# Performance work log

Measured on AMD Instinct MI355X. Metric: run time of the kernel, lower is better.

## Reference

```python
"""Hybrid decoder trunk: 4 interleaved layers (MLA, RWKV-7, MLA, RWKV-7), each a single SiLU-gated mixer sub-layer with a 4-head memory cross-attention head group.

Inputs:  x (BATCH, SEQ, D_MODEL) float32, mem (BATCH, 256, D_MODEL) float32,
         positions (BATCH, SEQ) int32 plus per-layer parameters.
Output:  (BATCH, SEQ, D_MODEL) float32, after the final RMSNorm.
"""
import jax
import jax.numpy as jnp
from jax import lax

D_MODEL = 1024
BATCH = 4
SEQ = 8192
DEPTH = 4

N_MEM = 256
X_HEADS = 4
X_HEAD_DIM = 128
X_WIDTH = X_HEADS * X_HEAD_DIM
MLA_HEADS = 12
QK_NOPE = 128
QK_ROPE = 64
V_HEAD = 128
Q_LORA = 384
KV_LORA = 256
ROPE_THETA = 10000.0
MIX_WIDTH = MLA_HEADS * V_HEAD
INNER = MIX_WIDTH + X_WIDTH
RWKV_HEAD = 64
RWKV_HEADS = MIX_WIDTH // RWKV_HEAD
DECAY_LORA = 64
ICLR_LORA = 64
GN_EPS = 64e-5
NORM_EPS = 1e-6
Q_BLOCK = 128
N_MIXERS = 2
N_MLA = (DEPTH + 1) // 2
N_RWKV = DEPTH // 2
MLA_IN = Q_LORA + KV_LORA + QK_ROPE + X_WIDTH + INNER
RWKV_SHIFT = 3 * MIX_WIDTH + DECAY_LORA + ICLR_LORA
RWKV_IN = RWKV_SHIFT + X_WIDTH + INNER


def split_cols(u, sizes):
    out, start = [], 0
    for n in sizes:
        out.append(u[..., start:start + n])
        start += n
    return out


def rmsnorm(x, g):
    xf = x.astype(jnp.float32)
    y = xf * lax.rsqrt(jnp.mean(xf * xf, axis=-1, keepdims=True) + NORM_EPS)
    return (y * g.astype(jnp.float32)).astype(x.dtype)


def rope_tables(positions):
    inv_freq = ROPE_THETA ** (-jnp.arange(0, QK_ROPE, 2, dtype=jnp.float32) / QK_ROPE)
    ang = positions.astype(jnp.float32)[..., None] * inv_freq
    return jnp.cos(ang), jnp.sin(ang)


def apply_rope(x, cos, sin):
    cos = cos.astype(x.dtype)
    sin = sin.astype(x.dtype)
    x1, x2 = x[..., 0::2], x[..., 1::2]
    return jnp.stack([x1 * cos - x2 * sin, x1 * sin + x2 * cos], axis=-1).reshape(x.shape)


def causal_block_attention(q_nope, q_rope, k_nope, k_rope, v):
    B, S, H, _ = q_nope.shape
    n_blocks = S // Q_BLOCK
    scale = (QK_NOPE + QK_ROPE) ** -0.5
    key_idx = jnp.arange(S)

    def to_blocks(t):
        return jnp.moveaxis(t.reshape(B, n_blocks, Q_BLOCK, *t.shape[2:]), 1, 0)

    def one_block(args):
        qn, qr, blk = args
        s = (jnp.einsum('bqhd,bkhd->bhqk', qn, k_nope)
             + jnp.einsum('bqhr,bkr->bhqk', qr, k_rope)).astype(jnp.float32) * scale
        q_idx = blk * Q_BLOCK + jnp.arange(Q_BLOCK)
        s = jnp.where(key_idx[None, :] <= q_idx[:, None], s, -jnp.inf)
        p = jax.nn.softmax(s, axis=-1).astype(v.dtype)
        return jnp.einsum('bhqk,bkhd->bqhd', p, v)

    out = lax.map(one_block, (to_blocks(q_nope), to_blocks(q_rope), jnp.arange(n_blocks)))
    return jnp.moveaxis(out, 0, 1).reshape(B, S, H * V_HEAD)


def mla_mixer(c_q, c_kv, k_rope_raw, cos, sin, q_norm_g, kv_norm_g, w_uq, w_ukv):
    B, S, _ = c_q.shape
    q = (rmsnorm(c_q, q_norm_g) @ w_uq).reshape(B, S, MLA_HEADS, QK_NOPE + QK_ROPE)
    q_nope = q[..., :QK_NOPE]
    q_rope = apply_rope(q[..., QK_NOPE:], cos[:, :, None, :], sin[:, :, None, :])
    kv = (rmsnorm(c_kv, kv_norm_g) @ w_ukv).reshape(B, S, MLA_HEADS, QK_NOPE + V_HEAD)
    k_nope, v = kv[..., :QK_NOPE], kv[..., QK_NOPE:]
    k_rope = apply_rope(k_rope_raw, cos, sin)
    return causal_block_attention(q_nope, q_rope, k_nope, k_rope, v)


def rwkv7_scan(r, w, k, v, kk, a):
    B, S, H, N = r.shape

    def step(state, inp):
        r_t, w_t, k_t, v_t, kk_t, a_t = inp
        sa = jnp.einsum('bhvk,bhk->bhv', state, -kk_t)
        state = (state * w_t[:, :, None, :]
                 + sa[..., None] * (kk_t * a_t)[:, :, None, :]
                 + v_t[..., None] * k_t[:, :, None, :])
        return state, jnp.einsum('bhvk,bhk->bhv', state, r_t)

    xs = tuple(jnp.moveaxis(t, 1, 0) for t in (r, w, k, v, kk, a))
    _, y = lax.scan(step, jnp.zeros((B, H, N, N), jnp.float32), xs)
    return jnp.moveaxis(y, 0, 1)


def rwkv7_mixer(u_shift, mu, w0, w2, a0, a2, k_k, k_a, r_k, gn_w, gn_b):
    B, S, _ = u_shift.shape
    f32 = jnp.float32
    u = u_shift.astype(f32)
    u_prev = jnp.pad(u[:, :-1], ((0, 0), (1, 0), (0, 0)))
    u = u + (u_prev - u) * mu.astype(f32)
    r, k, v, wd, ad = split_cols(u, (MIX_WIDTH, MIX_WIDTH, MIX_WIDTH, DECAY_LORA, ICLR_LORA))
    w = -jax.nn.softplus(-(w0.astype(f32) + jnp.tanh(wd) @ w2.astype(f32))) - 0.5
    decay = jnp.exp(-jnp.exp(w))
    a = jax.nn.sigmoid(a0.astype(f32) + ad @ a2.astype(f32))

    def heads(t):
        return t.reshape(B, S, RWKV_HEADS, RWKV_HEAD)

    kk = heads(k * k_k.astype(f32))
    kk = kk / jnp.maximum(jnp.linalg.norm(kk, axis=-1, keepdims=True), 1e-12)
    k = k * (1.0 + (a - 1.0) * k_a.astype(f32))
    r, decay, k, v, a = heads(r), heads(decay), heads(k), heads(v), heads(a)
    y = rwkv7_scan(r, decay, k, v, kk, a)
    mean = jnp.mean(y, axis=-1, keepdims=True)
    var = jnp.mean(jnp.square(y - mean), axis=-1, keepdims=True)
    y = (y - mean) * lax.rsqrt(var + GN_EPS)
    y = y * gn_w.astype(f32).reshape(RWKV_HEADS, RWKV_HEAD) + gn_b.astype(f32).reshape(RWKV_HEADS, RWKV_HEAD)
    bonus = jnp.sum(r * k * r_k.astype(f32).reshape(RWKV_HEADS, RWKV_HEAD), axis=-1, keepdims=True) * v
    return (y + bonus).reshape(B, S, MIX_WIDTH).astype(u_shift.dtype)


def memory_attention(q, mem_k, mem_v):
    B, S = q.shape[:2]
    s = jnp.einsum('bshd,bmhd->bhsm', q, mem_k).astype(jnp.float32) * X_HEAD_DIM ** -0.5
    p = jax.nn.softmax(s, axis=-1).astype(mem_v.dtype)
    return jnp.einsum('bhsm,bmhd->bshd', p, mem_v).reshape(B, S, X_WIDTH)


def setup_inputs(seed: int = 0) -> dict:
    key = jax.random.key(seed)
    ks = iter(jax.random.split(key, 32))

    def nrm(shape, scale):
        return scale * jax.random.normal(next(ks), shape, jnp.float32)

    def gain(shape):
        return 1.0 + nrm(shape, 0.02)

    def unif(shape, lo, hi):
        return jax.random.uniform(next(ks), shape, jnp.float32, lo, hi)

    x = nrm((BATCH, SEQ, D_MODEL), 1.0)
    mem = nrm((BATCH, N_MEM, D_MODEL), 1.0)
    offset = jax.random.randint(next(ks), (BATCH, 1), 0, 4096, dtype=jnp.int32)
    positions = (offset + jnp.arange(SEQ, dtype=jnp.int32)[None, :]).astype(jnp.int32)
    return {
        'x': x,
        'mem': mem,
        'positions': positions,
        'norm_g': gain((DEPTH, D_MODEL)),
        'mem_norm_g': gain((DEPTH, D_MODEL)),
        'w_mem_kv': nrm((DEPTH, D_MODEL, 2 * X_WIDTH), D_MODEL ** -0.5),
        'w_in_mla': nrm((N_MLA, D_MODEL, MLA_IN), D_MODEL ** -0.5),
        'mla_q_norm_g': gain((N_MLA, Q_LORA)),
        'mla_kv_norm_g': gain((N_MLA, KV_LORA)),
        'mla_w_uq': nrm((N_MLA, Q_LORA, MLA_HEADS * (QK_NOPE + QK_ROPE)), Q_LORA ** -0.5),
        'mla_w_ukv': nrm((N_MLA, KV_LORA, MLA_HEADS * (QK_NOPE + V_HEAD)), KV_LORA ** -0.5),
        'w_in_rwkv': nrm((N_RWKV, D_MODEL, RWKV_IN), D_MODEL ** -0.5),
        'rwkv_mu': unif((N_RWKV, RWKV_SHIFT), 0.0, 1.0),
        'rwkv_w0': unif((N_RWKV, MIX_WIDTH), -6.0, -1.0),
        'rwkv_w2': nrm((N_RWKV, DECAY_LORA, MIX_WIDTH), 0.1 * DECAY_LORA ** -0.5),
        'rwkv_a0': nrm((N_RWKV, MIX_WIDTH), 0.1),
        'rwkv_a2': nrm((N_RWKV, ICLR_LORA, MIX_WIDTH), 0.1 * ICLR_LORA ** -0.5),
        'rwkv_k_k': 0.85 + nrm((N_RWKV, MIX_WIDTH), 0.02),
        'rwkv_k_a': gain((N_RWKV, MIX_WIDTH)),
        'rwkv_r_k': nrm((N_RWKV, MIX_WIDTH), 0.1),
        'rwkv_gn_w': gain((N_RWKV, MIX_WIDTH)),
        'rwkv_gn_b': nrm((N_RWKV, MIX_WIDTH), 0.02),
        'w_out': nrm((DEPTH, INNER, D_MODEL), INNER ** -0.5),
        'final_g': gain((D_MODEL,)),
    }


def reference(x, mem, positions, norm_g, mem_norm_g, w_mem_kv, w_in_mla, mla_q_norm_g,
              mla_kv_norm_g, mla_w_uq, mla_w_ukv, w_in_rwkv, rwkv_mu, rwkv_w0, rwkv_w2,
              rwkv_a0, rwkv_a2, rwkv_k_k, rwkv_k_a, rwkv_r_k, rwkv_gn_w, rwkv_gn_b,
              w_out, final_g):
    B, S, _ = x.shape
    M = mem.shape[1]
    cos, sin = rope_tables(positions)
    for i in range(DEPTH):
        h = rmsnorm(x, norm_g[i])
        m = rmsnorm(mem, mem_norm_g[i])
        mem_k, mem_v = split_cols(m @ w_mem_kv[i], (X_WIDTH, X_WIDTH))
        mem_k = mem_k.reshape(B, M, X_HEADS, X_HEAD_DIM)
        mem_v = mem_v.reshape(B, M, X_HEADS, X_HEAD_DIM)
        j = i // N_MIXERS
        if i % N_MIXERS == 0:
            u = h @ w_in_mla[j]
            c_q, c_kv, k_rope_raw, q_mem, gate = split_cols(
                u, (Q_LORA, KV_LORA, QK_ROPE, X_WIDTH, INNER))
            mix = mla_mixer(c_q, c_kv, k_rope_raw, cos, sin, mla_q_norm_g[j],
                            mla_kv_norm_g[j], mla_w_uq[j], mla_w_ukv[j])
        else:
            u = h @ w_in_rwkv[j]
            u_shift, q_mem, gate = split_cols(u, (RWKV_SHIFT, X_WIDTH, INNER))
            mix = rwkv7_mixer(u_shift, rwkv_mu[j], rwkv_w0[j], rwkv_w2[j], rwkv_a0[j],
                              rwkv_a2[j], rwkv_k_k[j], rwkv_k_a[j], rwkv_r_k[j],
                              rwkv_gn_w[j], rwkv_gn_b[j])
        mem_out = memory_attention(q_mem.reshape(B, S, X_HEADS, X_HEAD_DIM), mem_k, mem_v)
        y = jnp.concatenate([mix, mem_out], axis=-1) * jax.nn.silu(gate)
        x = x + y @ w_out[i]
    return rmsnorm(x, final_g)
```

## Files before the change

### kernel.hip

```cpp
#include <hip/hip_runtime.h>
#include <hip/hip_cooperative_groups.h>
#include <cstdio>
#include <cstring>
namespace cg = cooperative_groups;

#define PROBE_MASK 0
#define EXTRA_SYNCS 0
#define HYP1 0
#define HYP2 0
#define HYP3 0
#define HYP4 0
#define HYP5 0
#ifndef MULTI_LAUNCH
#define MULTI_LAUNCH 0
#endif

#define DI __device__ __forceinline__
typedef unsigned short u16;
typedef __attribute__((ext_vector_type(8))) short bf16x8;
typedef __attribute__((ext_vector_type(16))) float f32x16;
typedef __attribute__((ext_vector_type(2))) __bf16 bf2_t;
typedef __attribute__((ext_vector_type(2))) float f2_t;
typedef __attribute__((ext_vector_type(4))) unsigned u32x4;
typedef __attribute__((ext_vector_type(2))) unsigned u32x2;
#define MFMA32(a, b, c) __builtin_amdgcn_mfma_f32_32x32x16_bf16((a), (b), (c), 0, 0, 0)

constexpr int SEQ = 8192, TC = 16384;
constexpr int LDU_M = 3264, LDU_R = 7296;
constexpr int M_CQ = 0, M_CKV = 384, M_KR = 640, M_QM = 704, M_GATE = 1216;
constexpr int R_R = 0, R_K = 1536, R_V = 3072, R_WD = 4608, R_AD = 4672, R_QM = 4736, R_GATE = 5248;
constexpr int SHIFTW = 4736;

constexpr size_t OFF_WT_MEMKV = 0;
constexpr size_t OFF_WT_INMLA = OFF_WT_MEMKV + 4ull * 1024 * 1024 * 2;
constexpr size_t OFF_WT_UQ    = OFF_WT_INMLA + 2ull * 3328 * 1024 * 2;
constexpr size_t OFF_WT_UKV   = OFF_WT_UQ + 2ull * 2304 * 384 * 2;
constexpr size_t OFF_WT_INRW  = OFF_WT_UKV + 2ull * 3072 * 256 * 2;
constexpr size_t OFF_WT_OUT   = OFF_WT_INRW + 2ull * 7296 * 1024 * 2;
constexpr size_t OFF_MEMH     = OFF_WT_OUT + 4ull * 1024 * 2048 * 2;
constexpr size_t OFF_MEMK     = OFF_MEMH + 4ull * 1024 * 1024 * 2;
constexpr size_t OFF_MEMVT    = OFF_MEMK + 4ull * 4 * 4 * 256 * 128 * 2;
constexpr size_t OFF_COS      = OFF_MEMVT + 4ull * 4 * 4 * 256 * 128 * 2;
constexpr size_t OFF_SIN      = OFF_COS + 32768ull * 32 * 4;
constexpr size_t OFF_CNT      = OFF_SIN + 32768ull * 32 * 4;
constexpr size_t OFF_BAR      = OFF_CNT + 4096;
constexpr size_t OFF_STATE    = OFF_BAR + 256;
constexpr size_t OFF_BND      = OFF_STATE + 96ull * 4096 * 4;
constexpr size_t OFF_H        = OFF_BND + 4ull * 4736 * 2 + 128;
constexpr size_t OFF_R        = OFF_H + 16384ull * 1024 * 2;
constexpr size_t OFF_U        = OFF_R;
constexpr size_t OFF_Q        = OFF_R + 16384ull * 3264 * 2;
constexpr size_t OFF_K        = OFF_Q + 2ull * 12 * 8192 * 192 * 2;
constexpr size_t OFF_VT       = OFF_K + 2ull * 12 * 8192 * 192 * 2;
constexpr size_t OFF_YR       = OFF_R + 16384ull * 7296 * 2;
constexpr size_t OFF_BV       = OFF_YR + 16384ull * 1536 * 2;
constexpr size_t OFF_ST       = OFF_BV + 16384ull * 1536 * 2;
constexpr size_t OFF_BS       = OFF_ST + 16384ull * 24 * 4 * 4;
constexpr size_t WS_NEED      = OFF_BS + 16384ull * 24 * 4;

constexpr int SMEM_BYTES = 110592;

struct Params {
  const float *x, *mem; const int* pos;
  const float *norm_g, *mem_norm_g, *w_mem_kv, *w_in_mla, *q_norm_g, *kv_norm_g, *w_uq, *w_ukv, *w_in_rwkv;
  const float *mu, *w0, *w2, *a0, *a2, *k_k, *k_a, *r_k, *gn_w, *gn_b, *w_out, *final_g;
// ... 81 lines not shown
    if (ukv) { const int hd = drow >> 8, dd = drow & 255; drow = (dd < 128) ? (hd * 128 + dd) : (1536 + hd * 128 + dd - 128); }
    transpose_tile(src + (size_t)m * K * N, dst + (size_t)m * dstr, K, N, tk, tn, drow, tile);
  }
  for (int i = bid * 256 + tid; i < 2 * 64 * 1024 / 8; i += G * 256) {
    int m = i / (64 * 1024 / 8), r = i - m * (64 * 1024 / 8);
    uint4 z; z.x = z.y = z.z = z.w = 0u;
    *(uint4*)((u16*)(ws + OFF_WT_INMLA) + (size_t)m * 3328 * 1024 + 3264ull * 1024 + (size_t)r * 8) = z;
  }
  float* cs = (float*)(ws + OFF_COS); float* sn = (float*)(ws + OFF_SIN);
  for (int i = bid * 256 + tid; i < 32768 * 32; i += G * 256) {
    int tk = i >> 5, pi = i & 31;
    float inv_freq = (float)exp2(-(double)(2 * pi) / 64.0 * 13.287712379549449);
    float ang = (float)p.pos[tk] * inv_freq;
    double rev = (double)ang * 0.15915494309189535;
    float fr = (float)(rev - rint(rev));
    cs[i] = __builtin_amdgcn_cosf(fr); sn[i] = __builtin_amdgcn_sinf(fr);
  }
  const int w = tid >> 6, lane = tid & 63;
  for (int row = bid * 4 + w; row < 4096; row += G * 4) {
    int L = row >> 10, m = row & 1023;
    rms_row_bf16(p.mem + (size_t)m * 1024, p.mem_norm_g + L * 1024, (u16*)(ws + OFF_MEMH) + (size_t)row * 1024, lane);
  }
}

DI void phase_norm(const Params& p, int L, int c) {
  const int tid = otid(), w = tid >> 6, lane = tid & 63;
  const bool rw = L & 1;
  const float* xs = (L == 0) ? p.x : p.out;
  u16* H = (u16*)(p.ws + OFF_H);
  for (int lr = blockIdx.x * 4 + w; lr < TC; lr += gridDim.x * 4) {
    int gt = gtok(rw, c, lr);
    rms_row_bf16(xs + (size_t)gt * 1024, p.norm_g + L * 1024, H + (size_t)lr * 1024, lane);
  }
}

DI void phase_final_norm(const Params& p, bool dry) {
  const int tid = otid(), w = tid >> 6, lane = tid & 63;
  for (int row = blockIdx.x * 4 + w; row < 32768; row += gridDim.x * 4) {
    float* xr = p.out + (size_t)row * 1024;
    float4 v[4]; float ss = 0.f;
#pragma unroll
    for (int i = 0; i < 4; ++i) { v[i] = *(const float4*)(xr + i * 256 + lane * 4); ss += v[i].x * v[i].x + v[i].y * v[i].y + v[i].z * v[i].z + v[i].w * v[i].w; }
    ss = wave_sum(ss);
    float rs = rsqrtf(ss * (1.f / 1024.f) + 1e-6f);
#pragma unroll
    for (int i = 0; i < 4; ++i) {
      float4 gg = *(const float4*)(p.final_g + i * 256 + lane * 4);
      float4 o; o.x = v[i].x * rs * gg.x; o.y = v[i].y * rs * gg.y; o.z = v[i].z * rs * gg.z; o.w = v[i].w * rs * gg.w;
      if (!dry) *(float4*)(xr + i * 256 + lane * 4) = o;
    }
  }
}

template <int TJ, bool SWAP, class Epi>
DI void gemm_phase(const u16* __restrict__ A, size_t strideAz, int lda, const u16* __restrict__ Bt, size_t strideBz, int ldb,
                   int Z, int Mt, int Nt, int GM, int K, char* smem, const Epi& epi, int vt) {
  constexpr int BN = 64 * TJ;
  constexpr int NB = BN / 32;
  const int tid = otid(), w = tid >> 6, lane = tid & 63, r = lane & 31, h = lane >> 5;
  const int wm = w >> 1, wn = w & 1;
  u16* As = (u16*)smem;
  u16* Bs = As + 2 * 256 * 72;
  const int G = gridDim.x, per = Mt * Nt, total = Z * per;
  const int lrow = tid >> 3, lcc = (tid & 7) * 8;
  const int nk = K >> 6;
  unsigned aoff[8], boff[NB];
#pragma unroll
  for (int i = 0; i < 8; ++i) aoff[i] = (unsigned)((lrow + 32 * i) * lda + lcc);
#pragma unroll
  for (int i = 0; i < NB; ++i) boff[i] = (unsigned)((lrow + 32 * i) * ldb + lcc);
  const int lds_st = lrow * 72 + lcc;
  for (int base = 0; base < total; base += G) {
    const int q = base + vt;
    if (q >= total) continue;
    const int z = q / per, qq = q - z * per;
    const int grp = qq / (GM * Nt), within = qq - grp * GM * Nt;
    const int mt = grp * GM + (within % GM), nt = within / GM;
    const u16* Ag = A + z * strideAz + (size_t)(mt * 256) * lda;
    const u16* Bg = Bt + z * strideBz + (size_t)(nt * BN) * ldb;
    u32x4 ra[8], rb[NB];
    f32x16 acc[4][TJ];
#pragma unroll
    for (int i = 0; i < 4; ++i)
#pragma unroll
      for (int j = 0; j < TJ; ++j)
#pragma unroll
        for (int e = 0; e < 16; ++e) acc[i][j][e] = 0.f;
    __syncthreads();
#pragma unroll
    for (int i = 0; i < 8; ++i) ra[i] = *(const u32x4*)(Ag + aoff[i]);
#pragma unroll
    for (int i = 0; i < NB; ++i) rb[i] = *(const u32x4*)(Bg + boff[i]);
#pragma unroll
    for (int i = 0; i < 8; ++i) *(u32x4*)(As + lds_st + (32 * i) * 72) = ra[i];
#pragma unroll
    for (int i = 0; i < NB; ++i) *(u32x4*)(Bs + lds_st + (32 * i) * 72) = rb[i];
#pragma unroll
    for (int i = 0; i < 8; ++i) ra[i] = *(const u32x4*)(Ag + 64 + aoff[i]);
#pragma unroll
    for (int i = 0; i < NB; ++i) rb[i] = *(const u32x4*)(Bg + 64 + boff[i]);
    __syncthreads();
    for (int kt2 = 0; kt2 < nk; kt2 += 2) {
#pragma unroll
      for (int u = 0; u < 2; ++u) {
        const int kt = kt2 + u;
        const u16* as = As + u * 256 * 72 + (128 * wm + r) * 72 + 8 * h;
        const u16* bs = Bs + u * BN * 72 + (32 * TJ * wn + r) * 72 + 8 * h;
        bf16x8 af[2][4], bfr[2][TJ];
#pragma unroll
        for (int i = 0; i < 4; ++i) af[0][i] = *(const bf16x8*)(as + (32 * i) * 72);
#pragma unroll
        for (int j = 0; j < TJ; ++j) bfr[0][j] = *(const bf16x8*)(bs + (32 * j) * 72);
#pragma unroll
        for (int ks = 0; ks < 4; ++ks) {
          if (ks < 3) {
#pragma unroll
            for (int i = 0; i < 4; ++i) af[(ks + 1) & 1][i] = *(const bf16x8*)(as + (32 * i) * 72 + 16 * (ks + 1));
#pragma unroll
            for (int j = 0; j < TJ; ++j) bfr[(ks + 1) & 1][j] = *(const bf16x8*)(bs + (32 * j) * 72 + 16 * (ks + 1));
          }
          __builtin_amdgcn_sched_barrier(0);
#pragma unroll
          for (int i = 0; i < 4; ++i)
#pragma unroll
            for (int j = 0; j < TJ; ++j)
              acc[i][j] = SWAP ? MFMA32(bfr[ks & 1][j], af[ks & 1][i], acc[i][j]) : MFMA32(af[ks & 1][i], bfr[ks & 1][j], acc[i][j]);
          if (ks == 0 && kt + 1 < nk) {
            u16* ad = As + (u ^ 1) * 256 * 72 + lds_st; u16* bd = Bs + (u ^ 1) * BN * 72 + lds_st;
#pragma unroll
            for (int i = 0; i < 8; ++i) *(u32x4*)(ad + (32 * i) * 72) = ra[i];
#pragma unroll
            for (int i = 0; i < NB; ++i) *(u32x4*)(bd + (32 * i) * 72) = rb[i];
#pragma unroll
            for (int i = 0; i < 6; ++i) { __builtin_amdgcn_sched_group_barrier(0x008, 1, 0); __builtin_amdgcn_sched_group_barrier(0x200, 2, 0); }
          }
          if (ks == 1 && kt + 2 < nk) {
            const u16* ag = Ag + (kt + 2) * 64; const u16* bg = Bg + (kt + 2) * 64;
#pragma unroll
            for (int i = 0; i < 8; ++i) ra[i] = *(const u32x4*)(ag + aoff[i]);
#pragma unroll
            for (int i = 0; i < NB; ++i) rb[i] = *(const u32x4*)(bg + boff[i]);
#pragma unroll
            for (int i = 0; i < 6; ++i) { __builtin_amdgcn_sched_group_barrier(0x008, 1, 0); __builtin_amdgcn_sched_group_barrier(0x020, 2, 0); }
          }
          __builtin_amdgcn_sched_barrier(0);
        }
        __syncthreads();
      }
    }
#pragma unroll
    for (int i = 0; i < 4; ++i)
#pragma unroll
      for (int j = 0; j < TJ; ++j) {
        if (SWAP) epi(z, mt * 256 + 128 * wm + 32 * i + r, nt * BN + 32 * TJ * wn + 32 * j, h, acc[i][j]);
        else epi(z, mt * 256 + 128 * wm + 32 * i, nt * BN + 32 * TJ * wn + 32 * j + r, h, acc[i][j]);
      }
  }
}

struct EpiStoreBf16 {
  u16* C; int ldc; int ncols; bool dry;
  DI void operator()(int z, int row, int colbase, int h, const f32x16& a) const {
    if (dry) return;
#pragma unroll
    for (int g = 0; g < 4; ++g) {
      const int col = colbase + 8 * g + 4 * h;
      if (col < ncols) {
        u32x2 pk = {pack2(a[4 * g], a[4 * g + 1]), pack2(a[4 * g + 2], a[4 * g + 3])};
        *(u32x2*)(C + (size_t)row * ldc + col) = pk;
      }
    }
  }
};
struct EpiResid {
  const float* xin; float* xout; bool rw; int c; bool dry;
  DI void operator()(int z, int row, int colbase, int h, const f32x16& a) const {
    if (dry) return;
    const size_t o = (size_t)gtok(rw, c, row) * 1024 + colbase + 4 * h;
#pragma unroll
    for (int g = 0; g < 4; ++g) {
      float4 v = *(const float4*)(xin + o + 8 * g);
      v.x += a[4 * g]; v.y += a[4 * g + 1]; v.z += a[4 * g + 2]; v.w += a[4 * g + 3];
      *(float4*)(xout + o + 8 * g) = v;
    }
  }
};
struct EpiUQ {
  u16* Q; const float* cs; const float* sn; int c; bool dry;
  DI void operator()(int z, int row, int colbase, int h, const f32x16& a) const {
    if (dry) return;
    const int head = colbase / 192, db = colbase - head * 192;
    const int lb = row >> 13, s = row & 8191;
    u16* qp = Q + ((size_t)(lb * 12 + head) * 8192 + s) * 192 + db + 4 * h;
    const size_t ti = (size_t)(c * 16384 + row) * 32;
#pragma unroll
    for (int g = 0; g < 4; ++g) {
      float v0 = a[4 * g], v1 = a[4 * g + 1], v2 = a[4 * g + 2], v3 = a[4 * g + 3];
      if (db >= 128) {
        const int pi = (db - 128 + 8 * g + 4 * h) >> 1;
        const float2 cc = *(const float2*)(cs + ti + pi), ss = *(const float2*)(sn + ti + pi);
        const float o0 = v0 * cc.x - v1 * ss.x, o1 = v0 * ss.x + v1 * cc.x;
// ... 197 lines not shown
      const u16* v0 = Vs + r * 72 + 8 * h;
      bf16x8 va[2][4];
#pragma unroll
      for (int dt = 0; dt < 4; ++dt) va[0][dt] = *(const bf16x8*)(v0 + (32 * dt) * 72);
      if (causal && kt * 64 + 63 > qmin) {
        const int qi = qmin + r;
#pragma unroll
        for (int e = 0; e < 16; ++e) {
          int key = kt * 64 + crow(e, h);
          if (key > qi) s0[e] = -INFINITY;
          if (key + 32 > qi) s1[e] = -INFINITY;
        }
      }
      float mx = fmaxf(s0[0], s1[0]);
#pragma unroll
      for (int e = 1; e < 16; ++e) mx = fmaxf(mx, fmaxf(s0[e], s1[e]));
      mx = fmaxf(mx, __shfl_xor(mx, 32));
      if (__builtin_amdgcn_ballot_w64((mx - m) * c > 8.f) != 0ull) {
        const float mn = fmaxf(m, mx);
        const float alpha = ex2((m - mn) * c);
        m = mn;
        l *= alpha;
#pragma unroll
        for (int dt = 0; dt < 4; ++dt)
#pragma unroll
          for (int e = 0; e < 16; ++e) o[dt][e] *= alpha;
      }
      const float mc = m * c;
      float ps = 0.f;
#pragma unroll
      for (int e = 0; e < 16; ++e) { s0[e] = ex2(fmaf(s0[e], c, -mc)); s1[e] = ex2(fmaf(s1[e], c, -mc)); ps += s0[e] + s1[e]; }
      l += ps;
      bf16x8 pf[4];
      {
        u32x4 t;
        t.x = pack2(s0[0], s0[1]); t.y = pack2(s0[2], s0[3]); t.z = pack2(s0[4], s0[5]); t.w = pack2(s0[6], s0[7]); pf[0] = __builtin_bit_cast(bf16x8, t);
        t.x = pack2(s0[8], s0[9]); t.y = pack2(s0[10], s0[11]); t.z = pack2(s0[12], s0[13]); t.w = pack2(s0[14], s0[15]); pf[1] = __builtin_bit_cast(bf16x8, t);
        t.x = pack2(s1[0], s1[1]); t.y = pack2(s1[2], s1[3]); t.z = pack2(s1[4], s1[5]); t.w = pack2(s1[6], s1[7]); pf[2] = __builtin_bit_cast(bf16x8, t);
        t.x = pack2(s1[8], s1[9]); t.y = pack2(s1[10], s1[11]); t.z = pack2(s1[12], s1[13]); t.w = pack2(s1[14], s1[15]); pf[3] = __builtin_bit_cast(bf16x8, t);
      }
#pragma unroll
      for (int kk = 0; kk < 4; ++kk) {
        if (kk < 3) {
#pragma unroll
          for (int dt = 0; dt < 4; ++dt) va[(kk + 1) & 1][dt] = *(const bf16x8*)(v0 + (32 * dt) * 72 + 16 * (kk + 1));
        }
        __builtin_amdgcn_sched_barrier(0);
#pragma unroll
        for (int dt = 0; dt < 4; ++dt) o[dt] = MFMA32(va[kk & 1][dt], pf[kk], o[dt]);
        __builtin_amdgcn_sched_barrier(0);
      }
    }
    __syncthreads();
  }
  const float lt = l + __shfl_xor(l, 32);
  const float inv = 1.f / lt;
  if (dry) return;
  u16* yrow = Yp + (size_t)(32 * w + r) * ldy;
#pragma unroll
  for (int dt = 0; dt < 4; ++dt)
#pragma unroll
    for (int g = 0; g < 4; ++g) {
      const int d = 32 * dt + 8 * g + 4 * h;
      uint2 gv = *(const uint2*)(yrow + d);
      float g0 = bf2f(gv.x & 0xffffu), g1 = bf2f(gv.x >> 16), g2 = bf2f(gv.y & 0xffffu), g3 = bf2f(gv.y >> 16);
      uint2 ov;
      ov.x = pack2(o[dt][4 * g] * inv * silu(g0), o[dt][4 * g + 1] * inv * silu(g1));
      ov.y = pack2(o[dt][4 * g + 2] * inv * silu(g2), o[dt][4 * g + 3] * inv * silu(g3));
      *(uint2*)(yrow + d) = ov;
    }
}

DI void memattn_item(const Params& p, int L, int c, int item, char* smem, bool dry) {
  const bool rw = L & 1;
  const int ldu = rw ? LDU_R : LDU_M, oq = rw ? R_QM : M_QM, og = rw ? R_GATE : M_GATE;
  const int tile = item >> 2, xh = item & 3;
  const int b = gtok(rw, c, tile * 128) >> 13;
  u16* U = (u16*)(p.ws + OFF_U);
  const u16* MK = (const u16*)(p.ws + OFF_MEMK) + (size_t)((L * 4 + b) * 4 + xh) * 256 * 128;
  const u16* MV = (const u16*)(p.ws + OFF_MEMVT) + (size_t)((L * 4 + b) * 4 + xh) * 128 * 256;
  attn_item<128>(U + (size_t)tile * 128 * ldu + oq + xh * 128, ldu, MK, MV, 256, 4, 0, false,
                 0.08838834764831845f * 1.4426950408889634f, U + (size_t)tile * 128 * ldu + og + 1536 + xh * 128, ldu, smem, dry);
}

DI void phase_attn(const Params& p, int L, int c, char* smem, int* s_item, bool dry) {
  int* cnt = (int*)(p.ws + OFF_CNT) + 64 + ((L * 2 + c) * 2 + (dry ? 1 : 0)) * 16;
  u16* U = (u16*)(p.ws + OFF_U);
  const u16* Q = (const u16*)(p.ws + OFF_Q); const u16* Kb = (const u16*)(p.ws + OFF_K); const u16* Vt = (const u16*)(p.ws + OFF_VT);
  const int xcc = (int)(__builtin_amdgcn_s_getreg((3 << 11) | 20) & 7u);
  for (int k = 0; k < 8; ++k) {
    const int x = (xcc + k) & 7;
    for (;;) {
      __syncthreads();
      if (otid() == 0) *s_item = atomicAdd(cnt + x, 1);
      __syncthreads();
      const int item = *s_item;
      if (item >= 192) break;
      const int qt = 63 - (item & 63), bh = 3 * x + (item >> 6);
      const int lb = bh / 12, head = bh - lb * 12;
      const int q0 = qt * 128;
      attn_item<192>(Q + ((size_t)(lb * 12 + head) * 8192 + q0) * 192, 192, Kb + (size_t)(lb * 12 + head) * 8192 * 192,
                     Vt + (size_t)(lb * 12 + head) * 128 * 8192, 8192, 2 * (qt + 1), q0, true,
                     0.07216878364870323f * 1.4426950408889634f,
                     U + (size_t)(lb * 8192 + q0) * LDU_M + M_GATE + head * 128, LDU_M, smem, dry);
    }
  }
  for (;;) {
    __syncthreads();
    if (otid() == 0) *s_item = atomicAdd(cnt + 8, 1);
    __syncthreads();
    const int item = *s_item;
    if (item >= 512) break;
    memattn_item(p, L, c, item, smem, dry);
  }
}

DI void scan_item(const Params& p, int L, int c, int item, char* smem, bool dry) {
  const int tid = otid(), w = tid >> 6, lane = tid & 63, r = lane & 31, h = lane >> 5;
  const int j = L >> 1;
  const int b = item / 48, rem = item - b * 48, head = rem >> 1, half = rem & 1;
  float* PA  = (float*)smem;
  float* LO  = PA;
  float* Vst = PA + 32 * 5 * 64;
  float* Yst = Vst + 32 * 32;
  float* PRM = Yst + 32 * 32;
  float* BON = PRM + 10 * 64;
  u16* A1  = (u16*)(BON + 32);
  u16* W2t = A1 + 2 * 32 * 72;
  const u16* U = (const u16*)(p.ws + OFF_U);
  const u16* BND = (const u16*)(p.ws + OFF_BND);
  u16* YR = (u16*)(p.ws + OFF_YR); u16* BV = (u16*)(p.ws + OFF_BV);
  float* ST = (float*)(p.ws + OFF_ST); float* BS = (float*)(p.ws + OFF_BS);
  float* STATE = (float*)(p.ws + OFF_STATE);
  __syncthreads();
  if (tid < 64) {
    const float* mu = p.mu + j * SHIFTW;
    const int hc = head * 64 + tid;
    PRM[0 * 64 + tid] = mu[R_R + hc]; PRM[1 * 64 + tid] = mu[R_K + hc]; PRM[2 * 64 + tid] = mu[R_WD + tid]; PRM[3 * 64 + tid] = mu[R_AD + tid];
    PRM[4 * 64 + tid] = p.w0[j * 1536 + hc]; PRM[5 * 64 + tid] = p.a0[j * 1536 + hc]; PRM[6 * 64 + tid] = p.k_k[j * 1536 + hc];
    PRM[7 * 64 + tid] = p.k_a[j * 1536 + hc]; PRM[8 * 64 + tid] = p.r_k[j * 1536 + hc];
    PRM[9 * 64 + tid] = (tid < 32) ? mu[R_V + head * 64 + 32 * half + tid] : 0.f;
  }
  for (int e = tid; e < 8192; e += 256) {
    int arr = e >> 12, jj = (e >> 6) & 63, cc = e & 63;
    const float* src = (arr ? p.a2 : p.w2) + (size_t)j * 64 * 1536;
    W2t[(arr * 64 + cc) * 72 + jj] = f2bf(src[jj * 1536 + head * 64 + cc]);
  }
  const int rowl = lane >> 3, ks = lane & 7, row32 = 8 * w + rowl;
  float S[8];
  {
    float* sp = STATE + ((size_t)((b * 24 + head) * 64 + 32 * half + row32)) * 64 + 8 * ks;
#pragma unroll
    for (int i = 0; i < 8; ++i) S[i] = (c == 0) ? 0.f : sp[i];
  }
  const int tt = tid >> 3, cs = tid & 7;
// ... 190 lines not shown
  for (int idx = blockIdx.x * 256 + otid(); idx < TC * 192; idx += G * 256) {
    const int lr = idx / 192, c8 = idx - lr * 192, ch0 = c8 * 8, head = ch0 >> 6;
    const float4 st = *(const float4*)(ST + (size_t)(lr * 24 + head) * 4);
    const float mean = (st.x + st.z) * (1.f / 64.f);
    const float var = (st.y + st.w) * (1.f / 64.f) - mean * mean;
    const float rstd = rsqrtf(fmaxf(var, 0.f) + 64e-5f);
    float y[8], bv[8], g[8], o[8];
    unpack8(*(const uint4*)(YR + (size_t)lr * 1536 + ch0), y);
    unpack8(*(const uint4*)(BV + (size_t)lr * 1536 + ch0), bv);
    u16* gp = U + (size_t)lr * LDU_R + R_GATE + ch0;
    unpack8(*(const uint4*)gp, g);
    const float* gw = p.gn_w + j * 1536 + ch0; const float* gb = p.gn_b + j * 1536 + ch0;
#pragma unroll
    for (int e = 0; e < 8; ++e) o[e] = ((y[e] - mean) * rstd * gw[e] + gb[e] + bv[e]) * silu(g[e]);
    if (!dry) *(uint4*)gp = pack8(o);
  }
  if (c == 0) {
    u16* BND = (u16*)(p.ws + OFF_BND);
    for (int idx = blockIdx.x * 256 + otid(); idx < 4 * (SHIFTW / 8); idx += G * 256) {
      const int b = idx / (SHIFTW / 8), cc = idx - b * (SHIFTW / 8);
      *(uint4*)(BND + (size_t)b * SHIFTW + cc * 8) = *(const uint4*)(U + (size_t)(b * 4096 + 4095) * LDU_R + cc * 8);
    }
  }
}

enum { PH_PREP = 0, PH_NORM, PH_GEMM_IN, PH_KVPREP, PH_GEMM_UP, PH_ATTN, PH_SCAN, PH_FINALIZE, PH_GEMM_OUT, PH_FINAL };
constexpr int NSTEPS = 46;

DI void decode_step(int step, int& ph, int& L, int& c) {
  if (step == 0) { ph = PH_PREP; L = 0; c = 0; return; }
  if (step == NSTEPS - 1) { ph = PH_FINAL; L = 0; c = 0; return; }
  int s = step - 1;
  int pr = s / 22, rem = s - pr * 22;
  if (rem < 12) {
    L = 2 * pr; c = rem / 6; int k = rem - c * 6;
    ph = (k == 0) ? PH_NORM : (k == 1) ? PH_GEMM_IN : (k == 2) ? PH_KVPREP : (k == 3) ? PH_GEMM_UP : (k == 4) ? PH_ATTN : PH_GEMM_OUT;
  } else {
    rem -= 12; L = 2 * pr + 1; c = rem / 5; int k = rem - c * 5;
    ph = (k == 0) ? PH_NORM : (k == 1) ? PH_GEMM_IN : (k == 2) ? PH_SCAN : (k == 3) ? PH_FINALIZE : PH_GEMM_OUT;
  }
}

DI void run_step(const Params& p, int ph, int L, int c, char* smem, int* s_item, bool dry_in, int vt) {
  const bool dry = dry_in && !(HYP5 && (ph == PH_GEMM_IN || ph == PH_GEMM_UP));
  char* ws = p.ws;
  const bool rw = L & 1;
  const int j = L >> 1;
  switch (ph) {
    case PH_PREP: phase_prep(p, smem); break;
    case PH_NORM:
      phase_norm(p, L, c);
      if (L == 0 && c == 0) {
        EpiMemKV epi{(u16*)(ws + OFF_MEMK), (u16*)(ws + OFF_MEMVT), false};
        gemm_phase<2, false>((const u16*)(ws + OFF_MEMH), 1024ull * 1024, 1024, (const u16*)(ws + OFF_WT_MEMKV), 1024ull * 1024, 1024, 4, 4, 8, 4, 1024, smem, epi, vt);
      }
      break;
    case PH_GEMM_IN:
      if (!rw) {
        EpiStoreBf16 epi{(u16*)(ws + OFF_U), LDU_M, LDU_M, dry};
        gemm_phase<2, true>((const u16*)(ws + OFF_H), 0, 1024, (const u16*)(ws + OFF_WT_INMLA) + (size_t)j * 3328 * 1024, 0, 1024, 1, 64, 26, 4, 1024, smem, epi, vt);
      } else {
        EpiStoreBf16 epi{(u16*)(ws + OFF_U), LDU_R, LDU_R, dry};
        gemm_phase<2, true>((const u16*)(ws + OFF_H), 0, 1024, (const u16*)(ws + OFF_WT_INRW) + (size_t)j * 7296 * 1024, 0, 1024, 1, 64, 57, 4, 1024, smem, epi, vt);
      }
      break;
    case PH_KVPREP: phase_kvprep(p, L, c, dry); break;
    case PH_GEMM_UP: {
      EpiUQ e1{(u16*)(ws + OFF_Q), (const float*)(ws + OFF_COS), (const float*)(ws + OFF_SIN), c, dry};
      gemm_phase<2, true>((const u16*)(ws + OFF_U) + M_CQ, 0, LDU_M, (const u16*)(ws + OFF_WT_UQ) + (size_t)j * 2304 * 384, 0, 384, 1, 64, 18, 4, 384, smem, e1, vt);
      EpiUK e2{(u16*)(ws + OFF_K), dry};
      gemm_phase<2, true>((const u16*)(ws + OFF_U) + M_CKV, 0, LDU_M, (const u16*)(ws + OFF_WT_UKV) + (size_t)j * 3072 * 256, 0, 256, 1, 64, 12, 4, 256, smem, e2, vt);
      EpiUV e3{(u16*)(ws + OFF_VT), dry};
      gemm_phase<2, false>((const u16*)(ws + OFF_U) + M_CKV, 0, LDU_M, (const u16*)(ws + OFF_WT_UKV) + (size_t)j * 3072 * 256 + 1536ull * 256, 0, 256, 1, 64, 12, 4, 256, smem, e3, vt);
    } break;
    case PH_ATTN: phase_attn(p, L, c, smem, s_item, dry); break;
    case PH_SCAN: phase_scan(p, L, c, smem, s_item, dry); break;
    case PH_FINALIZE: phase_finalize(p, L, c, dry); break;
    case PH_GEMM_OUT: {
      EpiResid epi{(L == 0) ? p.x : (const float*)p.out, p.out, rw, c, dry};
      gemm_phase<2, true>((const u16*)(ws + OFF_U) + (rw ? R_GATE : M_GATE), 0, rw ? LDU_R : LDU_M, (const u16*)(ws + OFF_WT_OUT) + (size_t)L * 1024 * 2048, 0, 2048,
                 1, 64, 8, 4, 2048, smem, epi, vt);
    } break;
    case PH_FINAL: phase_final_norm(p, dry); break;
  }
}

DI void grid_barrier(unsigned* bar, unsigned& epoch) {
  __syncthreads();
  ++epoch;
  if (threadIdx.x == 0) {
    __builtin_amdgcn_fence(__ATOMIC_RELEASE, "agent");
    asm volatile("s_waitcnt vmcnt(0)" ::: "memory");
    const unsigned target = epoch * gridDim.x;
    __hip_atomic_fetch_add(bar, 1u, __ATOMIC_RELAXED, __HIP_MEMORY_SCOPE_AGENT);
    unsigned spins = 0;
    while (__hip_atomic_load(bar, __ATOMIC_RELAXED, __HIP_MEMORY_SCOPE_AGENT) < target) {
      __builtin_amdgcn_s_sleep(2);
      if (++spins > (1u << 22)) break;
    }
    __builtin_amdgcn_fence(__ATOMIC_ACQUIRE, "agent");
    asm volatile("s_waitcnt vmcnt(0)" ::: "memory");
  }
  __syncthreads();
}

__global__ void __launch_bounds__(256, 1) hybrid_megakernel(Params p, int s_lo, int s_hi, int coop, int probe_mask) {
  __shared__ __attribute__((aligned(16))) char smem[SMEM_BYTES];
  __shared__ int s_item;
  unsigned* bar = (unsigned*)(p.ws + OFF_BAR);
  unsigned epoch = 0;
  if (coop == 2) cg::this_grid().sync();
  __shared__ int s_vt;
  int myx = 0, myrank = 0;
  if (coop && threadIdx.x == 0) {
    myx = (int)(__builtin_amdgcn_s_getreg((3 << 11) | 20) & 7u);
    myrank = (int)__hip_atomic_fetch_add(bar + 16 + myx, 1u, __ATOMIC_RELAXED, __HIP_MEMORY_SCOPE_AGENT);
  }
  int vt = blockIdx.x;
  {
    const int G = gridDim.x, t = blockIdx.x;
    vt = ((G & 7) == 0) ? ((t & 7) * (G >> 3) + (t >> 3)) : t;
  }
  for (int st = s_lo; st < s_hi; ++st) {
    int ph, L, c;
    decode_step(st, ph, L, c);
    for (int rep = ((probe_mask >> ph) & 1) ? 0 : 1; rep < 2; ++rep) {
      run_step(p, ph, L, c, smem, &s_item, rep == 0, vt);
      if (coop && (rep == 0 || st + 1 < s_hi)) grid_barrier(bar, epoch);
      if (coop) for (int xs = 0; xs < EXTRA_SYNCS; ++xs) grid_barrier(bar, epoch);
    }
    if (coop && st == s_lo) {
      if (threadIdx.x == 0) {
        const int G = gridDim.x;
// ... 44 lines not shown
```

Measured before the change: 13.34 ms.

## Deepen GEMM global prefetch with compile-time K and add pipelined attention variant

The GEMM phase now takes its K-tile count as a template parameter, fully unrolls the K loop, and keeps two register sets of global loads in flight. Global loads for tile kt+2 are issued at the top of each iteration instead of mid-tile. A new attention routine, attn_item_c, replaces the MLA attention call. It computes the next tile's QK scores while applying the softmax exponentials to the current tile, double-buffers K/V in LDS with register staging, and rescales the running max lazily, only when it grows past a threshold. The goal is to hide global-memory and softmax latency behind MFMA work, at the cost of higher register pressure and larger unrolled code.

```diff
diff --git a/kernel.hip b/kernel.hip
--- a/kernel.hip
+++ b/kernel.hip
@@ -11,6 +11,7 @@
 #define HYP3 0
 #define HYP4 0
 #define HYP5 0
+#define HYP6 0
 #ifndef MULTI_LAUNCH
 #define MULTI_LAUNCH 0
 #endif
@@ -198,7 +199,7 @@
   }
 }
 
-template <int TJ, bool SWAP, class Epi>
+template <int TJ, bool SWAP, int NK, class Epi>
 DI void gemm_phase(const u16* __restrict__ A, size_t strideAz, int lda, const u16* __restrict__ Bt, size_t strideBz, int ldb,
                    int Z, int Mt, int Nt, int GM, int K, char* smem, const Epi& epi, int vt) {
   constexpr int BN = 64 * TJ;
@@ -209,7 +210,6 @@
   u16* Bs = As + 2 * 256 * 72;
   const int G = gridDim.x, per = Mt * Nt, total = Z * per;
   const int lrow = tid >> 3, lcc = (tid & 7) * 8;
-  const int nk = K >> 6;
   unsigned aoff[8], boff[NB];
 #pragma unroll
   for (int i = 0; i < 8; ++i) aoff[i] = (unsigned)((lrow + 32 * i) * lda + lcc);
@@ -224,7 +224,7 @@
     const int mt = grp * GM + (within % GM), nt = within / GM;
     const u16* Ag = A + z * strideAz + (size_t)(mt * 256) * lda;
     const u16* Bg = Bt + z * strideBz + (size_t)(nt * BN) * ldb;
-    u32x4 ra[8], rb[NB];
+    u32x4 ra[2][8], rb[2][NB];
     f32x16 acc[4][TJ];
 #pragma unroll
     for (int i = 0; i < 4; ++i)
@@ -234,65 +234,62 @@
         for (int e = 0; e < 16; ++e) acc[i][j][e] = 0.f;
     __syncthreads();
 #pragma unroll
-    for (int i = 0; i < 8; ++i) ra[i] = *(const u32x4*)(Ag + aoff[i]);
-#pragma unroll
-    for (int i = 0; i < NB; ++i) rb[i] = *(const u32x4*)(Bg + boff[i]);
-#pragma unroll
-    for (int i = 0; i < 8; ++i) *(u32x4*)(As + lds_st + (32 * i) * 72) = ra[i];
-#pragma unroll
-    for (int i = 0; i < NB; ++i) *(u32x4*)(Bs + lds_st + (32 * i) * 72) = rb[i];
-#pragma unroll
-    for (int i = 0; i < 8; ++i) ra[i] = *(const u32x4*)(Ag + 64 + aoff[i]);
-#pragma unroll
-    for (int i = 0; i < NB; ++i) rb[i] = *(const u32x4*)(Bg + 64 + boff[i]);
+    for (int i = 0; i < 8; ++i) ra[0][i] = *(const u32x4*)(Ag + aoff[i]);
+#pragma unroll
+    for (int i = 0; i < NB; ++i) rb[0][i] = *(const u32x4*)(Bg + boff[i]);
+#pragma unroll
+    for (int i = 0; i < 8; ++i) ra[1][i] = *(const u32x4*)(Ag + 64 + aoff[i]);
+#pragma unroll
+    for (int i = 0; i < NB; ++i) rb[1][i] = *(const u32x4*)(Bg + 64 + boff[i]);
+#pragma unroll
+    for (int i = 0; i < 8; ++i) *(u32x4*)(As + lds_st + (32 * i) * 72) = ra[0][i];
+#pragma unroll
+    for (int i = 0; i < NB; ++i) *(u32x4*)(Bs + lds_st + (32 * i) * 72) = rb[0][i];
     __syncthreads();
-    for (int kt2 = 0; kt2 < nk; kt2 += 2) {
-#pragma unroll
-      for (int u = 0; u < 2; ++u) {
-        const int kt = kt2 + u;
-        const u16* as = As + u * 256 * 72 + (128 * wm + r) * 72 + 8 * h;
-        const u16* bs = Bs + u * BN * 72 + (32 * TJ * wn + r) * 72 + 8 * h;
-        bf16x8 af[2][4], bfr[2][TJ];
-#pragma unroll
-        for (int i = 0; i < 4; ++i) af[0][i] = *(const bf16x8*)(as + (32 * i) * 72);
-#pragma unroll
-        for (int j = 0; j < TJ; ++j) bfr[0][j] = *(const bf16x8*)(bs + (32 * j) * 72);
-#pragma unroll
-        for (int ks = 0; ks < 4; ++ks) {
-          if (ks < 3) {
-#pragma unroll
-            for (int i = 0; i < 4; ++i) af[(ks + 1) & 1][i] = *(const bf16x8*)(as + (32 * i) * 72 + 16 * (ks + 1));
-#pragma unroll
-            for (int j = 0; j < TJ; ++j) bfr[(ks + 1) & 1][j] = *(const bf16x8*)(bs + (32 * j) * 72 + 16 * (ks + 1));
-          }
-          __builtin_amdgcn_sched_barrier(0);
-#pragma unroll
-          for (int i = 0; i < 4; ++i)
-#pragma unroll
-            for (int j = 0; j < TJ; ++j)
-              acc[i][j] = SWAP ? MFMA32(bfr[ks & 1][j], af[ks & 1][i], acc[i][j]) : MFMA32(af[ks & 1][i], bfr[ks & 1][j], acc[i][j]);
-          if (ks == 0 && kt + 1 < nk) {
-            u16* ad = As + (u ^ 1) * 256 * 72 + lds_st; u16* bd = Bs + (u ^ 1) * BN * 72 + lds_st;
-#pragma unroll
-            for (int i = 0; i < 8; ++i) *(u32x4*)(ad + (32 * i) * 72) = ra[i];
-#pragma unroll
-            for (int i = 0; i < NB; ++i) *(u32x4*)(bd + (32 * i) * 72) = rb[i];
-#pragma unroll
-            for (int i = 0; i < 6; ++i) { __builtin_amdgcn_sched_group_barrier(0x008, 1, 0); __builtin_amdgcn_sched_group_barrier(0x200, 2, 0); }
-          }
-          if (ks == 1 && kt + 2 < nk) {
-            const u16* ag = Ag + (kt + 2) * 64; const u16* bg = Bg + (kt + 2) * 64;
-#pragma unroll
-            for (int i = 0; i < 8; ++i) ra[i] = *(const u32x4*)(ag + aoff[i]);
-#pragma unroll
-            for (int i = 0; i < NB; ++i) rb[i] = *(const u32x4*)(bg + boff[i]);
-#pragma unroll
-            for (int i = 0; i < 6; ++i) { __builtin_amdgcn_sched_group_barrier(0x008, 1, 0); __builtin_amdgcn_sched_group_barrier(0x020, 2, 0); }
-          }
-          __builtin_amdgcn_sched_barrier(0);
+#pragma unroll
+    for (int kt = 0; kt < NK; ++kt) {
+      constexpr int dummy = 0; (void)dummy;
+      const int u = kt & 1;
+      if (kt + 2 < NK) {
+        const u16* ag = Ag + (kt + 2) * 64; const u16* bg = Bg + (kt + 2) * 64;
+#pragma unroll
+        for (int i = 0; i < 8; ++i) ra[u][i] = *(const u32x4*)(ag + aoff[i]);
+#pragma unroll
+        for (int i = 0; i < NB; ++i) rb[u][i] = *(const u32x4*)(bg + boff[i]);
+      }
+      const u16* as = As + u * 256 * 72 + (128 * wm + r) * 72 + 8 * h;
+      const u16* bs = Bs + u * BN * 72 + (32 * TJ * wn + r) * 72 + 8 * h;
+      bf16x8 af[2][4], bfr[2][TJ];
+#pragma unroll
+      for (int i = 0; i < 4; ++i) af[0][i] = *(const bf16x8*)(as + (32 * i) * 72);
+#pragma unroll
+      for (int j = 0; j < TJ; ++j) bfr[0][j] = *(const bf16x8*)(bs + (32 * j) * 72);
+#pragma unroll
+      for (int ks = 0; ks < 4; ++ks) {
+        if (ks < 3) {
+#pragma unroll
+          for (int i = 0; i < 4; ++i) af[(ks + 1) & 1][i] = *(const bf16x8*)(as + (32 * i) * 72 + 16 * (ks + 1));
+#pragma unroll
+          for (int j = 0; j < TJ; ++j) bfr[(ks + 1) & 1][j] = *(const bf16x8*)(bs + (32 * j) * 72 + 16 * (ks + 1));
         }
-        __syncthreads();
-      }
+        __builtin_amdgcn_sched_barrier(0);
+#pragma unroll
+        for (int i = 0; i < 4; ++i)
+#pragma unroll
+          for (int j = 0; j < TJ; ++j)
+            acc[i][j] = SWAP ? MFMA32(bfr[ks & 1][j], af[ks & 1][i], acc[i][j]) : MFMA32(af[ks & 1][i], bfr[ks & 1][j], acc[i][j]);
+        if (ks == 0 && kt + 1 < NK) {
+          u16* ad = As + (u ^ 1) * 256 * 72 + lds_st; u16* bd = Bs + (u ^ 1) * BN * 72 + lds_st;
+#pragma unroll
+          for (int i = 0; i < 8; ++i) *(u32x4*)(ad + (32 * i) * 72) = ra[u ^ 1][i];
+#pragma unroll
+          for (int i = 0; i < NB; ++i) *(u32x4*)(bd + (32 * i) * 72) = rb[u ^ 1][i];
+#pragma unroll
+          for (int i = 0; i < 6; ++i) { __builtin_amdgcn_sched_group_barrier(0x008, 1, 0); __builtin_amdgcn_sched_group_barrier(0x200, 2, 0); }
+        }
+        __builtin_amdgcn_sched_barrier(0);
+      }
+      __syncthreads();
     }
 #pragma unroll
     for (int i = 0; i < 4; ++i)
@@ -596,6 +593,177 @@
       }
     }
     __syncthreads();
+  }
+  const float lt = l + __shfl_xor(l, 32);
+  const float inv = 1.f / lt;
+  if (dry) return;
+  u16* yrow = Yp + (size_t)(32 * w + r) * ldy;
+#pragma unroll
+  for (int dt = 0; dt < 4; ++dt)
+#pragma unroll
+    for (int g = 0; g < 4; ++g) {
+      const int d = 32 * dt + 8 * g + 4 * h;
+      uint2 gv = *(const uint2*)(yrow + d);
+      float g0 = bf2f(gv.x & 0xffffu), g1 = bf2f(gv.x >> 16), g2 = bf2f(gv.y & 0xffffu), g3 = bf2f(gv.y >> 16);
+      uint2 ov;
+      ov.x = pack2(o[dt][4 * g] * inv * silu(g0), o[dt][4 * g + 1] * inv * silu(g1));
+      ov.y = pack2(o[dt][4 * g + 2] * inv * silu(g2), o[dt][4 * g + 3] * inv * silu(g3));
+      *(uint2*)(yrow + d) = ov;
+    }
+}
+
+template <int DQK>
+DI void attn_item_c(const u16* __restrict__ Qp, int ldq, const u16* __restrict__ Kp, const u16* __restrict__ Vtp, int ldv,
+                    int nkt, int q0, float c, u16* Yp, int ldy, char* smem, bool dry) {
+  constexpr int KLD = DQK + 8;
+  constexpr int NKC = DQK * 64 / 8 / 256;
+  constexpr int NKS = DQK / 16;
+  constexpr int CPR = DQK / 8;
+  constexpr int BUFE = 64 * KLD + 128 * 72;
+  u16* L0 = (u16*)smem;
+  const int tid = otid(), w = tid >> 6, lane = tid & 63, r = lane & 31, h = lane >> 5;
+  bf16x8 qf[NKS];
+  {
+    const u16* qrow = Qp + (size_t)(32 * w + r) * ldq + 8 * h;
+#pragma unroll
+    for (int ks = 0; ks < NKS; ++ks) qf[ks] = *(const bf16x8*)(qrow + 16 * ks);
+  }
+  f32x16 o[4];
+#pragma unroll
+  for (int dt = 0; dt < 4; ++dt)
+#pragma unroll
+    for (int e = 0; e < 16; ++e) o[dt][e] = 0.f;
+  float m = -INFINITY, l = 0.f;
+  u32x4 kstA[NKC], vstA[4], kstB[NKC], vstB[4];
+  const int vd = tid >> 3, vc8 = tid & 7;
+  int kso[NKC];
+#pragma unroll
+  for (int i = 0; i < NKC; ++i) { int id = tid + 256 * i; int row = id / CPR, cc = id - row * CPR; kso[i] = row * KLD + cc * 8; }
+  const int vso = 64 * KLD + vd * 72 + 16 * (vc8 >> 1) + 4 * (vc8 & 1);
+  const int nktp = (nkt + 3) & ~3;
+  auto gload = [&](u32x4* ks_, u32x4* vs_, int j) {
+    const u16* kg = Kp + (size_t)(j + 1) * 64 * DQK;
+#pragma unroll
+    for (int i = 0; i < NKC; ++i) ks_[i] = *(const u32x4*)(kg + (size_t)(tid + 256 * i) * 8);
+#pragma unroll
+    for (int i = 0; i < 4; ++i) vs_[i] = *(const u32x4*)(Vtp + (size_t)j * 8192 + (size_t)(tid + 256 * i) * 8);
+  };
+  auto lstore = [&](const u32x4* ks_, const u32x4* vs_, u16* Lb) {
+#pragma unroll
+    for (int i = 0; i < NKC; ++i) *(u32x4*)(Lb + kso[i]) = ks_[i];
+#pragma unroll
+    for (int i = 0; i < 4; ++i) {
+      u16* dst = Lb + vso + (32 * i) * 72;
+      u32x2 lo = {vs_[i].x, vs_[i].y}, hi = {vs_[i].z, vs_[i].w};
+      *(u32x2*)dst = lo; *(u32x2*)(dst + 8) = hi;
+    }
+  };
+  __syncthreads();
+  gload(kstA, vstA, 0);
+  gload(kstB, vstB, 1);
+  f32x16 sa0, sa1, sb0, sb1;
+#pragma unroll
+  for (int e = 0; e < 16; ++e) { sa0[e] = 0.f; sa1[e] = 0.f; }
+  {
+    const u16* kr = Kp + (size_t)r * DQK + 8 * h;
+#pragma unroll
+    for (int ks = 0; ks < NKS; ++ks) {
+      bf16x8 a0 = *(const bf16x8*)(kr + 16 * ks), a1 = *(const bf16x8*)(kr + 32 * DQK + 16 * ks);
+      sa0 = MFMA32(a0, qf[ks], sa0); sa1 = MFMA32(a1, qf[ks], sa1);
+    }
+  }
+  lstore(kstA, vstA, L0);
+  gload(kstA, vstA, 2);
+  __syncthreads();
+  const int qmin = q0 + 32 * w;
+  const int qi = qmin + r;
+  auto body = [&](int kt, u32x4* wk, u32x4* wv, f32x16& s0, f32x16& s1, f32x16& n0, f32x16& n1) {
+    const u16* Ks = L0 + (kt & 1) * BUFE;
+    const u16* Vs = Ks + 64 * KLD;
+    u16* Ln = L0 + ((kt + 1) & 1) * BUFE;
+    const bool active = !(kt * 64 > qmin + 31);
+    if (kt * 64 + 63 > qmin) {
+#pragma unroll
+      for (int e = 0; e < 16; ++e) {
+        int key = kt * 64 + crow(e, h);
+        if (key > qi) s0[e] = -INFINITY;
+        if (key + 32 > qi) s1[e] = -INFINITY;
+      }
+    }
+    float mx = fmaxf(s0[0], s1[0]);
+#pragma unroll
+    for (int e = 1; e < 16; ++e) mx = fmaxf(mx, fmaxf(s0[e], s1[e]));
+    mx = fmaxf(mx, __shfl_xor(mx, 32));
+    if (__builtin_amdgcn_ballot_w64((mx - m) * c > 8.f) != 0ull) {
+      const float mn = fmaxf(m, mx);
+      const float alpha = ex2((m - mn) * c);
+      m = mn;
+      l *= alpha;
+#pragma unroll
+      for (int dt = 0; dt < 4; ++dt)
+#pragma unroll
+        for (int e = 0; e < 16; ++e) o[dt][e] *= alpha;
+    }
+    const float mc = m * c;
+#pragma unroll
+    for (int e = 0; e < 16; ++e) { n0[e] = 0.f; n1[e] = 0.f; }
+    const u16* k0 = Ks + r * KLD + 8 * h;
+    bf16x8 ka[2][2];
+    ka[0][0] = *(const bf16x8*)(k0); ka[0][1] = *(const bf16x8*)(k0 + 32 * KLD);
+    bf16x8 pf[4];
+    u32x4 pk[4];
+    float ps = 0.f;
+#pragma unroll
+    for (int ks = 0; ks < NKS; ++ks) {
+      if (ks + 1 < NKS) {
+        ka[(ks + 1) & 1][0] = *(const bf16x8*)(k0 + 16 * (ks + 1));
+        ka[(ks + 1) & 1][1] = *(const bf16x8*)(k0 + 32 * KLD + 16 * (ks + 1));
+      }
+      __builtin_amdgcn_sched_barrier(0);
+      n0 = MFMA32(ka[ks & 1][0], qf[ks], n0); n1 = MFMA32(ka[ks & 1][1], qf[ks], n1);
+      if (ks < 8) {
+#pragma unroll
+        for (int e4 = 0; e4 < 4; ++e4) {
+          const int e = (4 * ks + e4) & 15;
+          if (ks < 4) { s0[e] = ex2(fmaf(s0[e], c, -mc)); ps += s0[e]; }
+          else        { s1[e] = ex2(fmaf(s1[e], c, -mc)); ps += s1[e]; }
+        }
+      }
+      if (ks == 1) {
+        lstore(wk, wv, Ln);
+        gload(wk, wv, kt + 3);
+      }
+      if (ks == 4)  { pk[0].x = pack2(s0[0], s0[1]);  pk[0].y = pack2(s0[2], s0[3]);   pk[0].z = pack2(s0[4], s0[5]);   pk[0].w = pack2(s0[6], s0[7]); }
+      if (ks == 5)  { pk[1].x = pack2(s0[8], s0[9]);  pk[1].y = pack2(s0[10], s0[11]); pk[1].z = pack2(s0[12], s0[13]); pk[1].w = pack2(s0[14], s0[15]); }
+      if (ks == 8)  { pk[2].x = pack2(s1[0], s1[1]);  pk[2].y = pack2(s1[2], s1[3]);   pk[2].z = pack2(s1[4], s1[5]);   pk[2].w = pack2(s1[6], s1[7]); }
+      if (ks == 9)  { pk[3].x = pack2(s1[8], s1[9]);  pk[3].y = pack2(s1[10], s1[11]); pk[3].z = pack2(s1[12], s1[13]); pk[3].w = pack2(s1[14], s1[15]); }
+      __builtin_amdgcn_sched_barrier(0);
+    }
+    l += ps;
+#pragma unroll
+    for (int i = 0; i < 4; ++i) pf[i] = __builtin_bit_cast(bf16x8, pk[i]);
+    if (active) {
+      const u16* v0 = Vs + r * 72 + 8 * h;
+      bf16x8 va[2][4];
+#pragma unroll
+      for (int dt = 0; dt < 4; ++dt) va[0][dt] = *(const bf16x8*)(v0 + (32 * dt) * 72);
+#pragma unroll
+      for (int kk = 0; kk < 4; ++kk) {
+        if (kk < 3) {
+#pragma unroll
+          for (int dt = 0; dt < 4; ++dt) va[(kk + 1) & 1][dt] = *(const bf16x8*)(v0 + (32 * dt) * 72 + 16 * (kk + 1));
+        }
+        __builtin_amdgcn_sched_barrier(0);
+#pragma unroll
+        for (int dt = 0; dt < 4; ++dt) o[dt] = MFMA32(va[kk & 1][dt], pf[kk], o[dt]);
+        __builtin_amdgcn_sched_barrier(0);
+      }
+    }
+    __syncthreads();
+  };
+  for (int kt4 = 0; kt4 < nktp; kt4 += 4) {
+    body(kt4 + 0, kstB, vstB, sa0, sa1, sb0, sb1); body(kt4 + 1, kstA, vstA, sb0, sb1, sa0, sa1);
+    body(kt4 + 2, kstB, vstB, sa0, sa1, sb0, sb1); body(kt4 + 3, kstA, vstA, sb0, sb1, sa0, sa1);
   }
   const float lt = l + __shfl_xor(l, 32);
   const float inv = 1.f / lt;
@@ -643,8 +811,8 @@
       const int qt = 63 - (item & 63), bh = 3 * x + (item >> 6);
       const int lb = bh / 12, head = bh - lb * 12;
       const int q0 = qt * 128;
-      attn_item<192>(Q + ((size_t)(lb * 12 + head) * 8192 + q0) * 192, 192, Kb + (size_t)(lb * 12 + head) * 8192 * 192,
-                     Vt + (size_t)(lb * 12 + head) * 128 * 8192, 8192, 2 * (qt + 1), q0, true,
+      attn_item_c<192>(Q + ((size_t)(lb * 12 + head) * 8192 + q0) * 192, 192, Kb + (size_t)(lb * 12 + head) * 8192 * 192,
+                     Vt + (size_t)(lb * 12 + head) * 128 * 8192, 8192, 2 * (qt + 1), q0,
                      0.07216878364870323f * 1.4426950408889634f,
                      U + (size_t)(lb * 8192 + q0) * LDU_M + M_GATE + head * 128, LDU_M, smem, dry);
     }
@@ -941,33 +1109,33 @@
       phase_norm(p, L, c);
       if (L == 0 && c == 0) {
         EpiMemKV epi{(u16*)(ws + OFF_MEMK), (u16*)(ws + OFF_MEMVT), false};
-        gemm_phase<2, false>((const u16*)(ws + OFF_MEMH), 1024ull * 1024, 1024, (const u16*)(ws + OFF_WT_MEMKV), 1024ull * 1024, 1024, 4, 4, 8, 4, 1024, smem, epi, vt);
+        gemm_phase<2, false, 16>((const u16*)(ws + OFF_MEMH), 1024ull * 1024, 1024, (const u16*)(ws + OFF_WT_MEMKV), 1024ull * 1024, 1024, 4, 4, 8, 4, 1024, smem, epi, vt);
       }
       break;
     case PH_GEMM_IN:
       if (!rw) {
         EpiStoreBf16 epi{(u16*)(ws + OFF_U), LDU_M, LDU_M, dry};
-        gemm_phase<2, true>((const u16*)(ws + OFF_H), 0, 1024, (const u16*)(ws + OFF_WT_INMLA) + (size_t)j * 3328 * 1024, 0, 1024, 1, 64, 26, 4, 1024, smem, epi, vt);
+        gemm_phase<2, true, 16>((const u16*)(ws + OFF_H), 0, 1024, (const u16*)(ws + OFF_WT_INMLA) + (size_t)j * 3328 * 1024, 0, 1024, 1, 64, 26, 4, 1024, smem, epi, vt);
       } else {
         EpiStoreBf16 epi{(u16*)(ws + OFF_U), LDU_R, LDU_R, dry};
-        gemm_phase<2, true>((const u16*)(ws + OFF_H), 0, 1024, (const u16*)(ws + OFF_WT_INRW) + (size_t)j * 7296 * 1024, 0, 1024, 1, 64, 57, 4, 1024, smem, epi, vt);
+        gemm_phase<2, true, 16>((const u16*)(ws + OFF_H), 0, 1024, (const u16*)(ws + OFF_WT_INRW) + (size_t)j * 7296 * 1024, 0, 1024, 1, 64, 57, 4, 1024, smem, epi, vt);
       }
       break;
     case PH_KVPREP: phase_kvprep(p, L, c, dry); break;
     case PH_GEMM_UP: {
       EpiUQ e1{(u16*)(ws + OFF_Q), (const float*)(ws + OFF_COS), (const float*)(ws + OFF_SIN), c, dry};
-      gemm_phase<2, true>((const u16*)(ws + OFF_U) + M_CQ, 0, LDU_M, (const u16*)(ws + OFF_WT_UQ) + (size_t)j * 2304 * 384, 0, 384, 1, 64, 18, 4, 384, smem, e1, vt);
+      gemm_phase<2, true, 6>((const u16*)(ws + OFF_U) + M_CQ, 0, LDU_M, (const u16*)(ws + OFF_WT_UQ) + (size_t)j * 2304 * 384, 0, 384, 1, 64, 18, 4, 384, smem, e1, vt);
       EpiUK e2{(u16*)(ws + OFF_K), dry};
-      gemm_phase<2, true>((const u16*)(ws + OFF_U) + M_CKV, 0, LDU_M, (const u16*)(ws + OFF_WT_UKV) + (size_t)j * 3072 * 256, 0, 256, 1, 64, 12, 4, 256, smem, e2, vt);
+      gemm_phase<2, true, 4>((const u16*)(ws + OFF_U) + M_CKV, 0, LDU_M, (const u16*)(ws + OFF_WT_UKV) + (size_t)j * 3072 * 256, 0, 256, 1, 64, 12, 4, 256, smem, e2, vt);
       EpiUV e3{(u16*)(ws + OFF_VT), dry};
-      gemm_phase<2, false>((const u16*)(ws + OFF_U) + M_CKV, 0, LDU_M, (const u16*)(ws + OFF_WT_UKV) + (size_t)j * 3072 * 256 + 1536ull * 256, 0, 256, 1, 64, 12, 4, 256, smem, e3, vt);
+      gemm_phase<2, false, 4>((const u16*)(ws + OFF_U) + M_CKV, 0, LDU_M, (const u16*)(ws + OFF_WT_UKV) + (size_t)j * 3072 * 256 + 1536ull * 256, 0, 256, 1, 64, 12, 4, 256, smem, e3, vt);
     } break;
     case PH_ATTN: phase_attn(p, L, c, smem, s_item, dry); break;
     case PH_SCAN: phase_scan(p, L, c, smem, s_item, dry); break;
     case PH_FINALIZE: phase_finalize(p, L, c, dry); break;
     case PH_GEMM_OUT: {
       EpiResid epi{(L == 0) ? p.x : (const float*)p.out, p.out, rw, c, dry};
-      gemm_phase<2, true>((const u16*)(ws + OFF_U) + (rw ? R_GATE : M_GATE), 0, rw ? LDU_R : LDU_M, (const u16*)(ws + OFF_WT_OUT) + (size_t)L * 1024 * 2048, 0, 2048,
+      gemm_phase<2, true, 32>((const u16*)(ws + OFF_U) + (rw ? R_GATE : M_GATE), 0, rw ? LDU_R : LDU_M, (const u16*)(ws + OFF_WT_OUT) + (size_t)L * 1024 * 2048, 0, 2048,
                  1, 64, 8, 4, 2048, smem, epi, vt);
     } break;
     case PH_FINAL: phase_final_norm(p, dry); break;
```

Result: faster. 13.02 ms (-2.4%).
